# Performance work log

Measured on AMD Instinct MI355X. Metric: run time of the kernel, lower is better.

Reference implementation:

```python
"""One inference step (DEPTH layers) of a hybrid streaming encoder: parallel stick-breaking attention and HGRN2 branches merged by per-channel sigmoid gates, wrapped in a macaron pair of half-step SwiGLU FFNs, with 16 Hymba-style meta tokens prepended to every new stream.

Inputs:
  x_prompt      (BATCH, SEQ, D_MODEL)       first SEQ frames of BATCH new streams
  x_sample      (DEC_BATCH, DEC_SEQ, D_MODEL) next frames of DEC_BATCH running streams
  cache_sb_k/v  (DEPTH, DEC_BATCH, N_META + PAST_LEN, SB_HEADS, SB_HEAD_DIM) stick-breaking K/V rows: 16 pinned meta rows followed by the newest PAST_LEN frames
  state_hgrn    (DEPTH, DEC_BATCH, HG_HEADS, HG_HEAD_DIM, HG_HEAD_DIM) HGRN2 recurrent state
  + weights (see setup_inputs)
Returns the tuple
  (y_prompt       (BATCH, SEQ, D_MODEL),
   y_sample       (DEC_BATCH, DEC_SEQ, D_MODEL),
   prompt_sb_k    (DEPTH, BATCH, N_META + SEQ, SB_HEADS, SB_HEAD_DIM)   meta rows then frame rows,
   prompt_sb_v    (DEPTH, BATCH, N_META + SEQ, SB_HEADS, SB_HEAD_DIM),
   prompt_hgrn    (DEPTH, BATCH, HG_HEADS, HG_HEAD_DIM, HG_HEAD_DIM)  final state,
   sample_sb_k    (DEPTH, DEC_BATCH, DEC_SEQ, SB_HEADS, SB_HEAD_DIM)   new rows,
   sample_sb_v    (DEPTH, DEC_BATCH, DEC_SEQ, SB_HEADS, SB_HEAD_DIM),
   sample_hgrn    (DEPTH, DEC_BATCH, HG_HEADS, HG_HEAD_DIM, HG_HEAD_DIM) updated state)
"""
import jax, jax.numpy as jnp
from jax import lax
import numpy as np

D_MODEL = 1024
BATCH = 4
SEQ = 4096
DEPTH = 1
DEC_BATCH = 8
DEC_SEQ = 32
PAST_LEN = 2048

CHUNK = 64
N_META = 16
Q_BLOCK = 128
SB_HEADS = 8
SB_HEAD_DIM = 64
SB_WIDTH = SB_HEADS * SB_HEAD_DIM
HG_HEADS = 4
HG_HEAD_DIM = 128
HG_WIDTH = HG_HEADS * HG_HEAD_DIM
D_FF = 2816
EPS = 1e-6
IN_SPLITS = [SB_WIDTH, SB_WIDTH, SB_WIDTH, HG_WIDTH, HG_WIDTH, HG_WIDTH, HG_WIDTH, D_MODEL, D_MODEL]
N_IN = sum(IN_SPLITS)


def rmsnorm(x, g):
    xf = x.astype(jnp.float32)
    y = xf * lax.rsqrt(jnp.mean(xf * xf, axis=-1, keepdims=True) + EPS)
    return (y * g.astype(jnp.float32)).astype(x.dtype)


def half_ffn(x, g, w_gate, w_up, w_down):
    h = rmsnorm(x, g)
    return x + 0.5 * ((jax.nn.silu(h @ w_gate) * (h @ w_up)) @ w_down)


def sb_block(q, k, v, q_idx, k_idx):
    z = jnp.einsum('bqhd,bkhd->bhqk', q.astype(jnp.float32), k.astype(jnp.float32)) * (SB_HEAD_DIM ** -0.5)
    strict = k_idx[None, :] < q_idx[:, None]
    log_stay = jnp.where(strict, jax.nn.log_sigmoid(-z), 0.0)
    after = lax.cumsum(log_stay, axis=3, reverse=True) - log_stay
    a = jnp.where(strict, jnp.exp(jax.nn.log_sigmoid(z) + after), 0.0)
    return jnp.einsum('bhqk,bkhd->bqhd', a, v.astype(jnp.float32))


def sb_prompt(q, k, v):
    B, L, H, D = q.shape
    Lp = -(-L // Q_BLOCK) * Q_BLOCK
    pad = ((0, 0), (0, Lp - L), (0, 0), (0, 0))
    qp, kp, vp = jnp.pad(q, pad), jnp.pad(k, pad), jnp.pad(v, pad)
    n = Lp // Q_BLOCK
    qb = jnp.moveaxis(qp.reshape(B, n, Q_BLOCK, H, D), 1, 0)
    starts = jnp.arange(n, dtype=jnp.int32) * Q_BLOCK
    k_idx = jnp.arange(Lp, dtype=jnp.int32)
    out = lax.map(lambda a: sb_block(a[0], kp, vp, a[1] + jnp.arange(Q_BLOCK, dtype=jnp.int32), k_idx), (qb, starts))
    return jnp.moveaxis(out, 0, 1).reshape(B, Lp, H, D)[:, :L]


def hgrn_chunk(S, q, k, iv, logf):
    T = q.shape[1]
    b = jnp.cumsum(logf, axis=1)
    causal = jnp.arange(T)[:, None] >= jnp.arange(T)[None, :]
    diff = b[:, :, None] - b[:, None, :]
    decay = jnp.exp(jnp.where(causal[None, :, :, None, None], diff, -jnp.inf))
    scores = jnp.einsum('bthk,bshk,btshk->bhts', q, k, decay)
    o = jnp.einsum('bhts,bshv->bthv', scores, iv) + jnp.einsum('bthk,bhkv->bthv', q * jnp.exp(b), S)
    b_last = b[:, -1]
    S_new = jnp.exp(b_last)[..., None] * S + jnp.einsum('bshk,bshv->bhkv', k * jnp.exp(b_last[:, None] - b), iv)
    return o, S_new


def hgrn_prompt(q, k, iv, logf):
    B, L, H, K = q.shape
    V = iv.shape[-1]
    S0 = jnp.zeros((B, H, K, V), jnp.float32)
    o_meta, S = hgrn_chunk(S0, q[:, :N_META], k[:, :N_META], iv[:, :N_META], logf[:, :N_META])
    n = (L - N_META) // CHUNK
    blk = lambda a: jnp.moveaxis(a[:, N_META:].reshape(B, n, CHUNK, H, a.shape[-1]), 1, 0)

    def step(S, xs):
        o, S2 = hgrn_chunk(S, *xs)
        return S2, o

    S, outs = lax.scan(step, S, (blk(q), blk(k), blk(iv), blk(logf)))
    o_rest = jnp.moveaxis(outs, 0, 1).reshape(B, n * CHUNK, H, V)
    return jnp.concatenate([o_meta, o_rest], axis=1), S


def hgrn_lower_bounds(logits):
    p = jax.nn.softmax(logits.astype(jnp.float32), axis=0)
    return jnp.cumsum(p, axis=0) - p[0]


def setup_inputs(seed: int = 0) -> dict:
    key = jax.random.key(seed)
    ks = jax.random.split(key, 32)
    nrm = lambda k, s, sc: jax.random.normal(k, s, jnp.float32) * sc
    gain = lambda k, s: 1.0 + 0.02 * jax.random.normal(k, s, jnp.float32)
    L_cache = N_META + PAST_LEN
    return {
        'x_prompt': nrm(ks[0], (BATCH, SEQ, D_MODEL), 1.0),
        'x_sample': nrm(ks[1], (DEC_BATCH, DEC_SEQ, D_MODEL), 1.0),
        'cache_sb_k': nrm(ks[2], (DEPTH, DEC_BATCH, L_cache, SB_HEADS, SB_HEAD_DIM), 1.0),
        'cache_sb_v': nrm(ks[3], (DEPTH, DEC_BATCH, L_cache, SB_HEADS, SB_HEAD_DIM), 1.0),
        'state_hgrn': nrm(ks[4], (DEPTH, DEC_BATCH, HG_HEADS, HG_HEAD_DIM, HG_HEAD_DIM), 0.5),
        'meta_tokens': nrm(ks[5], (N_META, D_MODEL), 1.0),
        'ffn1_norm': gain(ks[6], (DEPTH, D_MODEL)),
        'ffn1_w_gate': nrm(ks[7], (DEPTH, D_MODEL, D_FF), D_MODEL ** -0.5),
        'ffn1_w_up': nrm(ks[8], (DEPTH, D_MODEL, D_FF), D_MODEL ** -0.5),
        'ffn1_w_down': nrm(ks[9], (DEPTH, D_FF, D_MODEL), D_FF ** -0.5),
        'mix_norm': gain(ks[10], (DEPTH, D_MODEL)),
        'w_in': nrm(ks[11], (DEPTH, D_MODEL, N_IN), D_MODEL ** -0.5),
        'b_gate': nrm(ks[12], (DEPTH, 2 * D_MODEL), 0.02),
        'hg_lb_logits': nrm(ks[13], (DEPTH + 1, HG_WIDTH), 0.1),
        'hg_out_norm': gain(ks[14], (DEPTH, HG_WIDTH)),
        'w_branch_a': nrm(ks[15], (DEPTH, SB_WIDTH, D_MODEL), SB_WIDTH ** -0.5),
        'w_branch_b': nrm(ks[16], (DEPTH, HG_WIDTH, D_MODEL), HG_WIDTH ** -0.5),
        'w_out': nrm(ks[17], (DEPTH, D_MODEL, D_MODEL), D_MODEL ** -0.5),
        'ffn2_norm': gain(ks[18], (DEPTH, D_MODEL)),
        'ffn2_w_gate': nrm(ks[19], (DEPTH, D_MODEL, D_FF), D_MODEL ** -0.5),
        'ffn2_w_up': nrm(ks[20], (DEPTH, D_MODEL, D_FF), D_MODEL ** -0.5),
        'ffn2_w_down': nrm(ks[21], (DEPTH, D_FF, D_MODEL), D_FF ** -0.5),
        'final_norm': gain(ks[22], (D_MODEL,)),
    }


def reference(x_prompt, x_sample, cache_sb_k, cache_sb_v, state_hgrn, meta_tokens,
              ffn1_norm, ffn1_w_gate, ffn1_w_up, ffn1_w_down, mix_norm, w_in, b_gate,
              hg_lb_logits, hg_out_norm, w_branch_a, w_branch_b, w_out,
              ffn2_norm, ffn2_w_gate, ffn2_w_up, ffn2_w_down, final_norm):
    lower = hgrn_lower_bounds(hg_lb_logits)
    split_at = np.cumsum(IN_SPLITS)[:-1].tolist()

    def pre_mix(x, l):
        x = half_ffn(x, ffn1_norm[l], ffn1_w_gate[l], ffn1_w_up[l], ffn1_w_down[l])
        h = rmsnorm(x, mix_norm[l])
        B, L, _ = h.shape
        qa, ka, va, zf, ih, qh, g, ga, gb = jnp.split(h @ w_in[l], split_at, axis=-1)
        heads_a = lambda a: a.reshape(B, L, SB_HEADS, SB_HEAD_DIM)
        heads_b = lambda a: a.astype(jnp.float32).reshape(B, L, HG_HEADS, HG_HEAD_DIM)
        lb = lower[l + 1]
        f = lb + (1.0 - lb) * jax.nn.sigmoid(zf.astype(jnp.float32))
        hg = (heads_b(qh), heads_b(1.0 - f), heads_b(ih), heads_b(jnp.log(f)))
        gates = jax.nn.sigmoid((jnp.concatenate([ga, gb], -1) + b_gate[l]).astype(jnp.float32))
        return x, (heads_a(qa), heads_a(ka), heads_a(va)), hg, g, gates

    def post_mix(x, l, oa, ob, g, gates):
        B, L, _ = x.shape
        on = ob * lax.rsqrt(jnp.mean(ob * ob, axis=-1, keepdims=True) + EPS) * hg_out_norm[l].astype(jnp.float32).reshape(HG_HEADS, HG_HEAD_DIM)
        ob = (on * jax.nn.silu(g.astype(jnp.float32).reshape(B, L, HG_HEADS, HG_HEAD_DIM))).reshape(B, L, HG_WIDTH).astype(x.dtype)
        oa = oa.reshape(B, L, SB_WIDTH).astype(x.dtype)
        gates = gates.astype(x.dtype)
        merged = gates[..., :D_MODEL] * (oa @ w_branch_a[l]) + gates[..., D_MODEL:] * (ob @ w_branch_b[l])
        x = x + merged @ w_out[l]
        return half_ffn(x, ffn2_norm[l], ffn2_w_gate[l], ffn2_w_up[l], ffn2_w_down[l])

    Bp = x_prompt.shape[0]
    xp = jnp.concatenate([jnp.broadcast_to(meta_tokens.astype(x_prompt.dtype)[None], (Bp, N_META, D_MODEL)), x_prompt], axis=1)
    pk, pv, ps = [], [], []
    for l in range(DEPTH):
        xp, (qa, ka, va), hg, g, gates = pre_mix(xp, l)
        oa = sb_prompt(qa, ka, va)
        ob, S = hgrn_prompt(*hg)
        xp = post_mix(xp, l, oa, ob, g, gates)
        pk.append(ka)
        pv.append(va)
        ps.append(S)
    y_prompt = rmsnorm(xp, final_norm)[:, N_META:]

    xs = x_sample
    T = xs.shape[1]
    Lc = cache_sb_k.shape[2]
    q_idx = Lc + jnp.arange(T, dtype=jnp.int32)
    k_idx = jnp.arange(Lc + T, dtype=jnp.int32)
    sk, sv, ss = [], [], []
    for l in range(DEPTH):
        xs, (qa, ka, va), hg, g, gates = pre_mix(xs, l)
        kk = jnp.concatenate([cache_sb_k[l], ka.astype(cache_sb_k.dtype)], axis=1)
        vv = jnp.concatenate([cache_sb_v[l], va.astype(cache_sb_v.dtype)], axis=1)
        oa = sb_block(qa, kk, vv, q_idx, k_idx)
        ob, S = hgrn_chunk(state_hgrn[l].astype(jnp.float32), *hg)
        xs = post_mix(xs, l, oa, ob, g, gates)
        sk.append(ka)
        sv.append(va)
        ss.append(S)
    y_sample = rmsnorm(xs, final_norm)

    return (y_prompt, y_sample, jnp.stack(pk), jnp.stack(pv), jnp.stack(ps), jnp.stack(sk), jnp.stack(sv), jnp.stack(ss))
```

## Files before the change

kernel.hip:

```cpp
#include <hip/hip_runtime.h>
#include <hip/hip_cooperative_groups.h>
#include <cstdio>
#include <cstdint>
namespace cg = cooperative_groups;
namespace pg8 {
#define PG8_LAS __attribute__((address_space(3)))
typedef unsigned short bf16_t;
typedef short bf16x8 __attribute__((ext_vector_type(8)));
typedef float f32x4 __attribute__((ext_vector_type(4)));
typedef unsigned u32x4 __attribute__((ext_vector_type(4)));
constexpr int BM = 256, BK = 64, HALF = 128, HTB = HALF * BK * 2  , STAGE_BYTES = 8 * HTB, NXCD = 8, WGM = 8;

__host__ __device__ __forceinline__ int lds_byte(int r, int c) { const int st = (r >> 4) * 2 + (c >> 5), rr = r & 15, cc = c & 31, ob = rr * 64 + cc * 2; return st * 1024 + (ob ^ (((ob >> 9) & 1) << 5)); }
__host__ __device__ __forceinline__ void stage_rc(int b, int& R, int& C) { const int st = b / 1024, sb = b % 1024, swz = sb ^ (((sb >> 9) & 1) << 5); R = (st >> 1) * 16 + swz / 64; C = (st & 1) * 32 + (swz % 64) / 2; }
__host__ __device__ __forceinline__ int perm32(int rho) { const int n = rho >> 4, i = rho & 15; return 8 * (i >> 2) + 4 * n + (i & 3); }

struct Unit { int pm, pn; };
struct Gemm { const bf16_t* A; const bf16_t* Bt; int M, N, K; };

struct StaticOrder {
    int nM, nN, nwg, G, c;
    __host__ __device__ void init(int M, int N, int G_, int c_) { nM = M / BM; nN = N / BM; nwg = nM * nN; G = G_; c = c_; }
    __host__ __device__ bool next(int i, Unit& u) const {
        const long L = (long)i * G + c; if (L >= nwg) return false;
        int wgid = (int)L; { const int q = nwg / NXCD, r = nwg % NXCD, xcd = wgid % NXCD, off = wgid / NXCD; wgid = (xcd < r ? xcd * (q + 1) : r * (q + 1) + (xcd - r) * q) + off; }
        const int nig = WGM * nN, gid = wgid / nig, fm = gid * WGM, gsz = (nM - fm) < WGM ? (nM - fm) : WGM;
        u.pm = fm + ((wgid % nig) % gsz); u.pn = (wgid % nig) / gsz; return true;
    }
    __device__ __forceinline__ void a_ready(const Unit&) const {}
    __device__ __forceinline__ void done(const Unit&) const {}
};

__device__ __forceinline__ unsigned cvt_pk_bf16(float lo, float hi) { unsigned r; asm volatile("v_cvt_pk_bf16_f32 %0, %1, %2" : "=v"(r) : "v"(lo), "v"(hi)); return r; }
template <class Epi, class Sched, bool ALIGN_EPI = false, bool SP2 = false>
__device__ __forceinline__ void gemm_phase(PG8_LAS unsigned char* lds, const Gemm g, const Sched S, const Epi E) {
    int tid_l = threadIdx.x; asm volatile("" : "+v"(tid_l)); const int tid = tid_l, wid = __builtin_amdgcn_readfirstlane(tid >> 6), lane = tid & 63, wr = wid >> 2, wc = wid & 3, fr = lane & 15, fq = lane >> 4;
    const int K = g.K, nt = K / BK;
    unsigned voffA[2], voffB[2];
#pragma unroll
    for (int i = 0; i < 2; ++i) { int R, C; stage_rc(tid * 16 + i * 8192, R, C); const int Rb = Epi::PERM ? ((R & ~31) + perm32(R & 31)) : R;
        voffA[i] = (unsigned)(R * K + C) * 2u; voffB[i] = (unsigned)(Rb * K + C) * 2u; }
    const size_t kstep = (size_t)(BK * 2);
    const size_t hstep = (size_t)HALF * K * 2;
    const size_t tstep = 2 * hstep;
    const unsigned ldsw = (unsigned)wid * 1024u;
    const int aoff = lds_byte(wr * 64 + fr, fq * 8), boff = lds_byte(wc * 32 + fr, fq * 8);
#define PG8_SA(b, h) (((b) * 2 + (h)) * HTB)
#define PG8_SB(b, h) ((4 + (b) * 2 + (h)) * HTB)
#define PG8_STAGE(bufoff, gbase, voff) do { _Pragma("unroll") for (int _i = 0; _i < 2; ++_i) \
        __builtin_amdgcn_global_load_lds((const unsigned*)((const char*)(gbase) + (voff)[_i]), (PG8_LAS unsigned*)(lds + (bufoff) + ldsw + _i * 8192), 16, 0, 0); } while (0)
#define PG8_LDA(dst, b, h) do { _Pragma("unroll") for (int m = 0; m < 4; ++m) _Pragma("unroll") for (int k = 0; k < 2; ++k) dst[m][k] = *(const PG8_LAS bf16x8*)(lds + PG8_SA(b, h) + aoff + m * 2048 + k * 1024); } while (0)
#define PG8_LDB(dst, b, h) do { _Pragma("unroll") for (int n = 0; n < 2; ++n) _Pragma("unroll") for (int k = 0; k < 2; ++k) dst[n][k] = *(const PG8_LAS bf16x8*)(lds + PG8_SB(b, h) + boff + n * 2048 + k * 1024); } while (0)
#define PG8_MMA(ai, bj, At, Bt) do { __builtin_amdgcn_s_setprio(1); _Pragma("unroll") for (int m = 0; m < 4; ++m) _Pragma("unroll") for (int n = 0; n < 2; ++n) _Pragma("unroll") for (int k = 0; k < 2; ++k) \
        acc[ai][bj][m][n] = __builtin_amdgcn_mfma_f32_16x16x32_bf16(Bt[n][k], At[m][k], acc[ai][bj][m][n], 0, 0, 0); __builtin_amdgcn_s_setprio(0); } while (0)
#define PG8_WAIT_V(n) asm volatile("s_waitcnt vmcnt(" #n ")" ::: "memory")
#define PG8_WAIT_L(n) asm volatile("s_waitcnt lgkmcnt(" #n ")" ::: "memory")
#define PG8_BAR __builtin_amdgcn_s_barrier()
#define PG8_SCHED __builtin_amdgcn_sched_barrier(0)
    Unit cur, nxt; int ui = 0;
    if (!S.next(0, cur)) return;
    f32x4 acc[2][2][4][2];
#pragma unroll
    for (int a = 0; a < 2; ++a)
#pragma unroll
        for (int b = 0; b < 2; ++b)
#pragma unroll
            for (int m = 0; m < 4; ++m)
#pragma unroll
                for (int n = 0; n < 2; ++n) acc[a][b][m][n] = (f32x4){0.f, 0.f, 0.f, 0.f};
    bf16x8 At[4][2], B0[2][2], B1[2][2];
    const char* cA = (const char*)g.A + (size_t)cur.pm * tstep; const char* cB = (const char*)g.Bt + (size_t)cur.pn * tstep;
    S.a_ready(cur);
    if constexpr (SP2) {
        PG8_STAGE(PG8_SB(0, 0), cB, voffB); PG8_STAGE(PG8_SB(0, 1), cB + hstep, voffB); PG8_STAGE(PG8_SA(0, 0), cA, voffA); PG8_STAGE(PG8_SA(0, 1), cA + hstep, voffA);
        if (wr == 1) PG8_BAR;
        PG8_WAIT_V(2); PG8_BAR;
        PG8_STAGE(PG8_SB(1, 0), cB + kstep, voffB); PG8_STAGE(PG8_SA(1, 0), cA + kstep, voffA); PG8_STAGE(PG8_SB(1, 1), cB + hstep + kstep, voffB);
        PG8_WAIT_V(6); PG8_BAR;
    } else {
        PG8_STAGE(PG8_SB(0, 0), cB, voffB); PG8_STAGE(PG8_SA(0, 0), cA, voffA); PG8_STAGE(PG8_SB(0, 1), cB + hstep, voffB); PG8_STAGE(PG8_SA(0, 1), cA + hstep, voffA);
        if (wr == 1) PG8_BAR;
        PG8_WAIT_V(4); PG8_BAR;
        PG8_STAGE(PG8_SB(1, 0), cB + kstep, voffB); PG8_STAGE(PG8_SA(1, 0), cA + kstep, voffA); PG8_STAGE(PG8_SB(1, 1), cB + hstep + kstep, voffB);
        PG8_WAIT_V(6); PG8_BAR;
    }
    for (;;) {
        const bool has_next = S.next(ui + 1, nxt);
        const char* nA = has_next ? (const char*)g.A + (size_t)nxt.pm * tstep : cA; const char* nB = has_next ? (const char*)g.Bt + (size_t)nxt.pn * tstep : cB;
        for (int t = 0; t < nt; t += 2) {
            const bool last = (t == nt - 2);
            const char* a1 = cA + (size_t)(t + 1) * kstep;
            const char* a2 = last ? nA : cA + (size_t)(t + 2) * kstep; const char* b2 = last ? nB : cB + (size_t)(t + 2) * kstep;
            const char* a3 = a2 + kstep; const char* b3 = b2 + kstep;
            if (last && has_next) S.a_ready(nxt);
            if constexpr (SP2) {
            PG8_LDB(B0, 0, 0); PG8_LDB(B1, 0, 1); PG8_SCHED; PG8_LDA(At, 0, 0); PG8_STAGE(PG8_SA(1, 1), a1 + hstep, voffA);
            PG8_WAIT_V(8); PG8_WAIT_L(0); PG8_BAR; PG8_MMA(0, 0, At, B0); PG8_MMA(0, 1, At, B1); PG8_BAR; PG8_SCHED;
            PG8_LDA(At, 0, 1); PG8_STAGE(PG8_SB(0, 0), b2, voffB); PG8_STAGE(PG8_SB(0, 1), b2 + hstep, voffB); PG8_STAGE(PG8_SA(0, 0), a2, voffA);
            PG8_WAIT_V(8); PG8_WAIT_L(0); PG8_BAR; PG8_MMA(1, 0, At, B0); PG8_MMA(1, 1, At, B1); PG8_BAR; PG8_SCHED;
            PG8_LDB(B0, 1, 0); PG8_LDB(B1, 1, 1); PG8_SCHED; PG8_LDA(At, 1, 0); PG8_STAGE(PG8_SA(0, 1), a2 + hstep, voffA);
            PG8_WAIT_V(8); PG8_WAIT_L(0); PG8_BAR; PG8_MMA(0, 0, At, B0); PG8_MMA(0, 1, At, B1); PG8_BAR; PG8_SCHED;
            PG8_LDA(At, 1, 1); PG8_STAGE(PG8_SB(1, 0), b3, voffB); PG8_STAGE(PG8_SB(1, 1), b3 + hstep, voffB); PG8_STAGE(PG8_SA(1, 0), a3, voffA);
            PG8_WAIT_V(8); PG8_WAIT_L(0); PG8_BAR; PG8_MMA(1, 0, At, B0); PG8_MMA(1, 1, At, B1); PG8_BAR; PG8_SCHED;
            } else {
            PG8_LDB(B0, 0, 0); PG8_SCHED; PG8_LDA(At, 0, 0); PG8_STAGE(PG8_SA(1, 1), a1 + hstep, voffA);
            PG8_WAIT_L(8); PG8_BAR; PG8_WAIT_L(0); PG8_MMA(0, 0, At, B0); PG8_BAR; PG8_SCHED;
            PG8_LDB(B1, 0, 1); PG8_STAGE(PG8_SB(0, 0), b2, voffB);
            PG8_BAR; PG8_WAIT_L(0); PG8_MMA(0, 1, At, B1); PG8_BAR;
            PG8_LDA(At, 0, 1); PG8_STAGE(PG8_SA(0, 0), a2, voffA);
            PG8_BAR; PG8_WAIT_L(0); PG8_MMA(1, 0, At, B0); PG8_BAR; PG8_SCHED;
            PG8_STAGE(PG8_SB(0, 1), b2 + hstep, voffB);
            PG8_WAIT_V(6); PG8_BAR; PG8_MMA(1, 1, At, B1); PG8_BAR;
            PG8_LDB(B0, 1, 0); PG8_SCHED; PG8_LDA(At, 1, 0); PG8_STAGE(PG8_SA(0, 1), a2 + hstep, voffA);
            PG8_WAIT_L(8); PG8_BAR; PG8_WAIT_L(0); PG8_MMA(0, 0, At, B0); PG8_BAR; PG8_SCHED;
            PG8_LDB(B1, 1, 1); PG8_STAGE(PG8_SB(1, 0), b3, voffB);
            PG8_BAR; PG8_WAIT_L(0); PG8_MMA(0, 1, At, B1); PG8_BAR;
            PG8_LDA(At, 1, 1); PG8_STAGE(PG8_SA(1, 0), a3, voffA);
            PG8_BAR; PG8_WAIT_L(0); PG8_MMA(1, 0, At, B0); PG8_BAR; PG8_SCHED;
            PG8_STAGE(PG8_SB(1, 1), b3 + hstep, voffB);
            PG8_WAIT_V(6); PG8_BAR; PG8_MMA(1, 1, At, B1); PG8_BAR;
            }
        }
        if constexpr (ALIGN_EPI) { if (wr == 0) PG8_BAR; }
        if constexpr (!Epi::AFTER_DRAIN) { E(acc, cur, wr, wc, fr, fq); S.done(cur); }
        if (!has_next) break;
#pragma unroll
        for (int a = 0; a < 2; ++a)
#pragma unroll
            for (int b = 0; b < 2; ++b)
#pragma unroll
                for (int m = 0; m < 4; ++m)
#pragma unroll
                    for (int n = 0; n < 2; ++n) acc[a][b][m][n] = (f32x4){0.f, 0.f, 0.f, 0.f};
        cur = nxt; cA = nA; cB = nB; ++ui;
        if constexpr (ALIGN_EPI) { if (wr == 1) PG8_BAR; }
    }
    PG8_WAIT_V(0);
    if constexpr (!ALIGN_EPI) { if (wr == 0) PG8_BAR; }
    PG8_BAR;
    if constexpr (Epi::AFTER_DRAIN) { E.fused(acc, cur, wr, wc, fr, fq, lds, wid, lane); S.done(cur); }
#undef PG8_SA
#undef PG8_SB
#undef PG8_STAGE
#undef PG8_LDA
#undef PG8_LDB
#undef PG8_MMA
#undef PG8_WAIT_V
#undef PG8_WAIT_L
#undef PG8_BAR
#undef PG8_SCHED
}
}

#define LAS __attribute__((address_space(3)))
typedef unsigned short bf16;
typedef float f32x4 __attribute__((ext_vector_type(4)));
typedef float f32x16 __attribute__((ext_vector_type(16)));
typedef short bf16x8 __attribute__((ext_vector_type(8)));
typedef unsigned u32x4 __attribute__((ext_vector_type(4)));
typedef unsigned u32x2 __attribute__((ext_vector_type(2)));
typedef float f32x2 __attribute__((ext_vector_type(2)));
using pg8::cvt_pk_bf16;

constexpr int NWAVES = 8, NTHREADS = 512;
constexpr int D = 1024, FF = 2816, NIN = 5632;
constexpr int MP = 16384;
constexpr int MS = 256;
constexpr int MO = MP + MS;
constexpr int MX = MO + 16;
constexpr int MPAD = 16896;
constexpr int LP = 4112;
constexpr int LC = 2064;
constexpr float EPS = 1e-6f;
constexpr float LOG2E = 1.4426950408889634f;
constexpr float QSCALE = 0.125f * LOG2E;
constexpr float SB_EXIT = 152.0f;

constexpr size_t O_YP = 0, O_YS = 16777216, O_PK = 17039360, O_PV = 25460736, O_PH = 33882112, O_SK = 34144256, O_SV = 34275328, O_SH = 34406400;
constexpr size_t WS_WGU1 = 0, WS_WD1 = 11534336, WS_WIN = 17301504, WS_WA = 28835840, WS_WB = 29884416, WS_WOUT = 30932992, WS_WGU2 = 33030144, WS_WD2 = 44564480;
constexpr size_t WS_SS = 50331648, SS_BYTES = (size_t)MPAD * 16 * 4;
constexpr size_t WS_XN = 54657024, WS_ACT = 89260032;
constexpr size_t WS_KKH = 184418304, WS_QB = 201719808, WS_QH = 219021312, WS_IVTP = 236322816, WS_IVTS = 253165568, WS_END = 253689856;
constexpr size_t WS_GA = WS_ACT, WS_GB = WS_ACT + 34603008, WS_SG = WS_ACT + 69206016;
constexpr int LDS_BYTES = 147456;
constexpr size_t WS_CTL = 253689856, CTL_BYTES = 16384;
constexpr int LDS_BARST = 131072 + 64;

struct Args { const float* in[23]; float* out; unsigned char* ws; };
typedef const Args __attribute__((address_space(4)))* ArgsP;
__device__ __forceinline__ ArgsP argsp() { ArgsP p = (ArgsP)__builtin_amdgcn_kernarg_segment_ptr(); asm volatile("" : "+s"(p)); return p; }
enum { I_XP = 0, I_XS, I_CK, I_CV, I_ST, I_META, I_N1, I_WG1, I_WU1, I_WD1, I_NMIX, I_WIN, I_BG, I_LB, I_HGN, I_WA, I_WB, I_WOUT, I_N2, I_WG2, I_WU2, I_WD2, I_NF };

__device__ __forceinline__ float wave_sum(float v) {
#pragma unroll
    for (int o = 1; o < 64; o <<= 1) v += __shfl_xor(v, o);
    return v;
}
__device__ __forceinline__ float ex2(float x) { return __builtin_amdgcn_exp2f(x); }
__device__ __forceinline__ float lg2(float x) { return __builtin_amdgcn_logf(x); }
__device__ __forceinline__ float sigmoidf_(float x) { return 1.0f / (1.0f + ex2(-x * LOG2E)); }
__device__ __forceinline__ float rstd_from_ss(const float* ss, int r) {
    const f32x4* p = (const f32x4*)(ss + (size_t)r * 16);
    f32x4 a = p[0], b = p[1], c = p[2], d = p[3];
    float s = ((a.x + a.y) + (a.z + a.w)) + ((b.x + b.y) + (b.z + b.w)) + ((c.x + c.y) + (c.z + c.w)) + ((d.x + d.y) + (d.z + d.w));
    return rsqrtf(s * (1.0f / 1024.0f) + EPS);
}
__device__ __forceinline__ const float* xin_row(ArgsP A, int r) {
    if (r < MP) return A->in[I_XP] + (size_t)r * D;
    if (r < MO) return A->in[I_XS] + (size_t)(r - MP) * D;
    if (r < MX) return A->in[I_META] + (size_t)(r - MO) * D;
    return nullptr;
}

__device__ __forceinline__ void p0_transpose_item(const float* W, int K, int N, bf16* WT, int il, LAS float* scr, int item, int lane) {
    const int nblk = N / 32, kb = item / nblk, nb = item % nblk, k0 = 64 * kb, n0 = 32 * nb;
#pragma unroll 8
    for (int i = 0; i < 32; ++i) { const int kk = 2 * i + (lane >> 5); scr[kk * 33 + (lane & 31)] = W[(size_t)(k0 + kk) * N + n0 + (lane & 31)]; }
    asm volatile("s_waitcnt lgkmcnt(0)" ::: "memory");
    const int rbase = il == 0 ? n0 : ((n0 >> 7) * 256 + (n0 & 127) + (il == 2 ? 128 : 0));
    const int c = lane & 7;
#pragma unroll
    for (int j = 0; j < 4; ++j) { const int n = (lane >> 3) + 8 * j; const LAS float* s = scr + (8 * c) * 33 + n;
        u32x4 o; o.x = cvt_pk_bf16(s[0 * 33], s[1 * 33]); o.y = cvt_pk_bf16(s[2 * 33], s[3 * 33]); o.z = cvt_pk_bf16(s[4 * 33], s[5 * 33]); o.w = cvt_pk_bf16(s[6 * 33], s[7 * 33]);
        *(u32x4*)(WT + (size_t)(rbase + n) * K + k0 + 8 * c) = o; }
    asm volatile("s_waitcnt lgkmcnt(0)" ::: "memory");
}
__device__ __forceinline__ void p0_weights(ArgsP A, LAS unsigned char* lds, int wave, int lane, int gw, int NGW, bool late) {
    LAS float* scr = (LAS float*)(lds + wave * 16384);
    unsigned char* ws = A->ws;
    constexpr int I_GU = (D / 64) * (FF / 32), I_DN = (FF / 64) * (D / 32), I_IN = (D / 64) * (NIN / 32), I_BR = (512 / 64) * (D / 32), I_OU = (D / 64) * (D / 32);
    constexpr int N_EARLY = 2 * I_GU + I_DN + I_IN, N_LATE = 2 * I_BR + I_OU + 2 * I_GU + I_DN;
    if (!late) {
        for (int it = gw; it < N_EARLY; it += NGW) {
            int r = it;
            if (r < I_GU) { p0_transpose_item(A->in[I_WG1], D, FF, (bf16*)(ws + WS_WGU1), 1, scr, r, lane); continue; } r -= I_GU;
            if (r < I_GU) { p0_transpose_item(A->in[I_WU1], D, FF, (bf16*)(ws + WS_WGU1), 2, scr, r, lane); continue; } r -= I_GU;
            if (r < I_DN) { p0_transpose_item(A->in[I_WD1], FF, D, (bf16*)(ws + WS_WD1), 0, scr, r, lane); continue; } r -= I_DN;
// ... 8 lines not shown
            if (r < I_GU) { p0_transpose_item(A->in[I_WG2], D, FF, (bf16*)(ws + WS_WGU2), 1, scr, r, lane); continue; } r -= I_GU;
            if (r < I_GU) { p0_transpose_item(A->in[I_WU2], D, FF, (bf16*)(ws + WS_WGU2), 2, scr, r, lane); continue; } r -= I_GU;
            p0_transpose_item(A->in[I_WD2], FF, D, (bf16*)(ws + WS_WD2), 0, scr, r, lane);
        }
    }
}
__device__ __forceinline__ void p0_phase(ArgsP A, LAS unsigned char* lds, int wave, int lane) {
    const int G = gridDim.x, gw = blockIdx.x * NWAVES + wave, NGW = G * NWAVES;
    unsigned char* ws = A->ws;
    p0_weights(A, lds, wave, lane, gw, NGW, false);
    bf16* XN = (bf16*)(ws + WS_XN); float* SS0 = (float*)(ws + WS_SS);
    const f32x4* g1 = (const f32x4*)A->in[I_N1] + lane;
    for (int m = gw; m < MPAD; m += NGW) {
        const float* xr = xin_row(A, m);
        unsigned long long* o8 = (unsigned long long*)(XN + (size_t)m * D) + lane;
        float s = 0.f;
        if (xr) {
            const f32x4* x4 = (const f32x4*)xr + lane;
#pragma unroll
            for (int j = 0; j < 4; ++j) { f32x4 v = x4[64 * j]; const f32x4 g = g1[64 * j]; s += (v.x * v.x + v.y * v.y) + (v.z * v.z + v.w * v.w);
                o8[64 * j] = (unsigned long long)cvt_pk_bf16(v.x * g.x, v.y * g.y) | ((unsigned long long)cvt_pk_bf16(v.z * g.z, v.w * g.w) << 32); }
        } else {
#pragma unroll
            for (int j = 0; j < 4; ++j) o8[64 * j] = 0ull;
        }
        s = wave_sum(s);
        if (lane < 16) SS0[(size_t)m * 16 + lane] = lane == 0 ? s : 0.f;
    }
}

struct EpiSwiGLU {
    static constexpr bool PERM = true, AFTER_DRAIN = false;
    bf16* act; const float* ss;
    __device__ __forceinline__ void operator()(const f32x4 (&acc)[2][2][4][2], const pg8::Unit& u, int wr, int wc, int fr, int fq) const {
        const int col0 = u.pn * 128 + wc * 32 + 8 * fq;
#pragma unroll
        for (int ai = 0; ai < 2; ++ai)
#pragma unroll
            for (int m = 0; m < 4; ++m) {
                const int r = u.pm * 256 + ai * 128 + wr * 64 + m * 16 + fr;
                const float rs = rstd_from_ss(ss, r);
                float o[8];
#pragma unroll
                for (int n = 0; n < 2; ++n)
#pragma unroll
                    for (int e = 0; e < 4; ++e) { const float g = acc[ai][0][m][n][e] * rs, up = acc[ai][1][m][n][e] * rs; o[4 * n + e] = g * up / (1.0f + ex2(-g * LOG2E)); }
                u32x4 w; w.x = cvt_pk_bf16(o[0], o[1]); w.y = cvt_pk_bf16(o[2], o[3]); w.z = cvt_pk_bf16(o[4], o[5]); w.w = cvt_pk_bf16(o[6], o[7]);
                *(u32x4*)(act + (size_t)r * FF + col0) = w;
            }
    }
};
template <int SRC_INPUTS, int HALF_SCALE, int HAS_XN> struct EpiResid {
    static constexpr bool PERM = false, AFTER_DRAIN = false;
    const float* xp; const float* xs; const float* xm; float* X; bf16* XN; const float* gnext; float* ss;
    __device__ __forceinline__ void operator()(const f32x4 (&acc)[2][2][4][2], const pg8::Unit& u, int wr, int wc, int fr, int fq) const {
        const int col0 = u.pn * 256 + wc * 32 + 4 * fq;
#pragma unroll
        for (int ai = 0; ai < 2; ++ai)
#pragma unroll
            for (int m = 0; m < 4; ++m) {
                const int r = u.pm * 256 + ai * 128 + wr * 64 + m * 16 + fr;
                const float* srow = SRC_INPUTS ? (r < MP ? xp + (size_t)r * D : (r < MO ? xs + (size_t)(r - MP) * D : (r < MX ? xm + (size_t)(r - MO) * D : nullptr))) : (X + (size_t)r * D);
                float s = 0.f;
#pragma unroll
                for (int bj = 0; bj < 2; ++bj)
#pragma unroll
                    for (int n = 0; n < 2; ++n) {
                        const int c = col0 + bj * 128 + n * 16;
                        f32x4 v = acc[ai][bj][m][n] * (HALF_SCALE ? 0.5f : 1.0f);
                        if (srow) v += *(const f32x4*)(srow + c);
                        s += (v.x * v.x + v.y * v.y) + (v.z * v.z + v.w * v.w);
                        if (r < MO) *(f32x4*)(X + (size_t)r * D + c) = v;
                        if (HAS_XN) { const f32x4 g = *(const f32x4*)(gnext + c); u32x2 w; w.x = cvt_pk_bf16(v.x * g.x, v.y * g.y); w.y = cvt_pk_bf16(v.z * g.z, v.w * g.w); *(u32x2*)(XN + (size_t)r * D + c) = w; }
                    }
                s += __shfl_xor(s, 16); s += __shfl_xor(s, 32);
                if (fq == 0) ss[(size_t)r * 16 + u.pn * 4 + wc] = s;
            }
    }
};
struct EpiWin {
    static constexpr bool PERM = false, AFTER_DRAIN = false;
    unsigned char* ws; float* out; const float* lbp; const float* bgp; const float* ss;
    template <int TYPE> __device__ __forceinline__ void run(const f32x4 (&acc)[2][2][4][2], const pg8::Unit& u, int wr, int wc, int fr, int fq, int cbase) const {
        const int col0 = u.pn * 256 + wc * 32 + 4 * fq - cbase;
#pragma unroll
        for (int ai = 0; ai < 2; ++ai)
#pragma unroll
            for (int m = 0; m < 4; ++m) {
                const int r = u.pm * 256 + ai * 128 + wr * 64 + m * 16 + fr;
                const int rlim = (TYPE == 0 || TYPE >= 6) ? MO : MX;
                if (r < rlim) {
                const float rs = rstd_from_ss(ss, r);
#pragma unroll
                for (int bj = 0; bj < 2; ++bj)
#pragma unroll
                    for (int n = 0; n < 2; ++n) {
                        const int cc = col0 + bj * 128 + n * 16;
                        const f32x4 v = acc[ai][bj][m][n] * rs;
                        if (TYPE == 0) {
                            u32x2 w; w.x = cvt_pk_bf16(v.x * QSCALE, v.y * QSCALE); w.y = cvt_pk_bf16(v.z * QSCALE, v.w * QSCALE); *(u32x2*)((bf16*)(ws + WS_QB) + (size_t)r * 512 + cc) = w;
                        } else if (TYPE == 1 || TYPE == 2) {
                            const size_t ob = TYPE == 2 ? O_PV : O_PK, os = TYPE == 2 ? O_SV : O_SK;
                            if (r < MP) { const int b = r >> 12, t = r & 4095; *(f32x4*)(out + ob + ((size_t)(b * LP + 16 + t)) * 512 + cc) = v; }
                            else if (r < MO) { *(f32x4*)(out + os + (size_t)(r - MP) * 512 + cc) = v; }
                            else { const int mm = r - MO;
#pragma unroll
                                for (int b = 0; b < 4; ++b) *(f32x4*)(out + ob + ((size_t)(b * LP + mm)) * 512 + cc) = v; }
                        } else if (TYPE == 3) {
                            const f32x4 l0 = *(const f32x4*)(lbp + cc), l1 = *(const f32x4*)(lbp + 512 + cc);
                            _Float16 h[4];
#pragma unroll
                            for (int e = 0; e < 4; ++e) { const float oml = 1.0f / (1.0f + ex2((l1[e] - l0[e]) * LOG2E));
                                h[e] = (_Float16)(oml / (1.0f + ex2(v[e] * LOG2E))); }
                            u32x2 w; w.x = (unsigned)__builtin_bit_cast(unsigned short, h[0]) | ((unsigned)__builtin_bit_cast(unsigned short, h[1]) << 16);
                            w.y = (unsigned)__builtin_bit_cast(unsigned short, h[2]) | ((unsigned)__builtin_bit_cast(unsigned short, h[3]) << 16);
                            *(u32x2*)((unsigned short*)(ws + WS_KKH) + (size_t)r * 512 + cc) = w;
                        } else if (TYPE == 4) {
                            const int h = cc >> 7, vv = cc & 127;
                            const unsigned w01 = cvt_pk_bf16(v.x, v.y), w23 = cvt_pk_bf16(v.z, v.w);
                            const bf16 e0 = (bf16)(w01 & 0xffffu), e1 = (bf16)(w01 >> 16), e2 = (bf16)(w23 & 0xffffu), e3 = (bf16)(w23 >> 16);
                            if (r < MP) { const int b = r >> 12, t = r & 4095; bf16* p = (bf16*)(ws + WS_IVTP) + ((size_t)((b * 4 + h) * 128 + vv)) * LP + 16 + t; p[0] = e0; p[LP] = e1; p[2 * LP] = e2; p[3 * LP] = e3; }
                            else if (r < MO) { const int s = (r - MP) >> 5, t = (r - MP) & 31; bf16* p = (bf16*)(ws + WS_IVTS) + ((size_t)((s * 4 + h) * 128 + vv)) * 64 + t; p[0] = e0; p[64] = e1; p[128] = e2; p[192] = e3; }
                            else { const int mm = r - MO;
#pragma unroll
                                for (int b = 0; b < 4; ++b) { bf16* p = (bf16*)(ws + WS_IVTP) + ((size_t)((b * 4 + h) * 128 + vv)) * LP + mm; p[0] = e0; p[LP] = e1; p[2 * LP] = e2; p[3 * LP] = e3; } }
                        } else if (TYPE == 5) {
                            u32x2 w; w.x = cvt_pk_bf16(v.x, v.y); w.y = cvt_pk_bf16(v.z, v.w); *(u32x2*)((bf16*)(ws + WS_QH) + (size_t)r * 512 + cc) = w;
                        } else if (TYPE == 6) {
                            float o[4];
#pragma unroll
                            for (int e = 0; e < 4; ++e) o[e] = v[e] / (1.0f + ex2(-v[e] * LOG2E));
                            u32x2 w; w.x = cvt_pk_bf16(o[0], o[1]); w.y = cvt_pk_bf16(o[2], o[3]); *(u32x2*)((bf16*)(ws + WS_SG) + (size_t)r * 512 + cc) = w;
// ... 360 lines not shown
            __builtin_amdgcn_fence(__ATOMIC_ACQUIRE, "agent");
            xb_add(&bar[XB_XGEN(b.x)], 1u);
            asm volatile("s_waitcnt vmcnt(0)" ::: "memory");
        } else {
            XB_SPIN(xb_ld(&bar[XB_XGEN(b.x)]) == gen, bar);
            __builtin_amdgcn_fence(__ATOMIC_ACQUIRE, "agent");
            asm volatile("s_waitcnt vmcnt(0)" ::: "memory");
        }
    }
    __syncthreads();
}

__global__ void __launch_bounds__(NTHREADS, 2) mega_fwd(Args Aunused) {
    extern __shared__ __attribute__((aligned(16))) unsigned char lds_raw[];
    LAS unsigned char* lds = (LAS unsigned char*)lds_raw;
    cg::grid_group grid = cg::this_grid();
#define GRID_SYNC_CG() do { asm volatile("s_waitcnt vmcnt(0)" ::: "memory"); grid.sync(); \
        if (threadIdx.x < 64) { __builtin_amdgcn_fence(__ATOMIC_ACQUIRE, "agent"); asm volatile("s_waitcnt vmcnt(0)" ::: "memory"); } __syncthreads(); } while (0)
#define GRID_SYNC() xcd_barrier(xbar)
    if (threadIdx.x < 2) ((volatile LAS unsigned*)(lds + LDS_BARST))[threadIdx.x] = 0u;
    __syncthreads();
    const XcdBarrier xbar = xcd_barrier_post((unsigned*)(argsp()->ws + WS_CTL), (volatile LAS unsigned*)(lds + LDS_BARST));
#define TIDL ({ int t_ = threadIdx.x; asm volatile("" : "+v"(t_)); t_; })
#define LANE (tid & 63)
#define WAVE (__builtin_amdgcn_readfirstlane(tid >> 6))
#define GX ((int)gridDim.x)
#define BX ((int)blockIdx.x)
#define SSP(A, i) ((float*)((A)->ws + WS_SS + (size_t)(i) * SS_BYTES))

#ifndef REP_P0
#define REP_P0 1
#endif
#ifndef REP_P1
#define REP_P1 1
#endif
#ifndef REP_P2
#define REP_P2 1
#endif
#ifndef REP_SYNC
#define REP_SYNC 0
#endif
    for (int rep = 0; rep < REP_P0; ++rep) {
    { const int tid = TIDL; p0_phase(argsp(), lds, WAVE, LANE); }
    if (argsp()->out == nullptr) GRID_SYNC_CG();
    GRID_SYNC();
    }
    for (int rep = 0; rep < REP_SYNC; ++rep) GRID_SYNC();
    for (int rep = 0; rep < REP_P1; ++rep) {
    { ArgsP A = argsp(); unsigned char* ws = A->ws; pg8::Gemm g{(const bf16*)(ws + WS_XN), (const bf16*)(ws + WS_WGU1), MPAD, 2 * FF, D}; pg8::StaticOrder S; S.init(MPAD, 2 * FF, GX, BX); EpiSwiGLU E{(bf16*)(ws + WS_ACT), SSP(A, 0)};
      pg8::gemm_phase<EpiSwiGLU, pg8::StaticOrder, true, true>(lds, g, S, E); }
    GRID_SYNC();
    }
    for (int rep = 0; rep < REP_P2; ++rep) {
    { ArgsP A = argsp(); unsigned char* ws = A->ws; pg8::Gemm g{(const bf16*)(ws + WS_ACT), (const bf16*)(ws + WS_WD1), MPAD, D, FF}; pg8::StaticOrder S; S.init(MPAD, D, GX, BX);
      EpiResid<1, 1, 1> E{A->in[I_XP], A->in[I_XS], A->in[I_META], A->out, (bf16*)(ws + WS_XN), A->in[I_NMIX], SSP(A, 1)};
      pg8::gemm_phase<EpiResid<1, 1, 1>, pg8::StaticOrder, true, true>(lds, g, S, E); }
    GRID_SYNC();
    }
#ifndef REP_P3
#define REP_P3 1
#endif
#ifndef REP_P34
#define REP_P34 1
#endif
    for (int rep34 = 0; rep34 < REP_P34; ++rep34) {
    for (int rep3 = 0; rep3 < REP_P3; ++rep3) {
    { ArgsP A = argsp(); unsigned char* ws = A->ws; pg8::Gemm g{(const bf16*)(ws + WS_XN), (const bf16*)(ws + WS_WIN), MPAD, NIN, D}; pg8::StaticOrder S; S.init(MPAD, NIN, GX, BX); EpiWin E{ws, A->out, A->in[I_LB], A->in[I_BG], SSP(A, 1)};
      pg8::gemm_phase<EpiWin, pg8::StaticOrder, true, true>(lds, g, S, E); }
    GRID_SYNC();
    }
#ifdef REP_PREP
    { const int tid = TIDL; for (int it = BX; it < NPREP; it += GX) hgrn_prep<false>(argsp(), lds, it, tid); }
#endif
    { const int tid = TIDL; for (int it = BX; it < NPREP; it += GX) hgrn_prep<true>(argsp(), lds, it, tid); }
    GRID_SYNC();
    {
        const int G = GX, bx = BX; const int tid = TIDL;
        const int abase = G > 48 ? 48 : 0, na = G - abase;
#ifdef REP_SCAN
        for (int it = bx; it < 48; it += G) hgrn_scan<false>(argsp(), lds, it, tid);
#endif
        for (int it = bx; it < 48; it += G) hgrn_scan<true>(argsp(), lds, it, tid);
#ifdef REP_ATT
        if (bx >= abase) for (int it = (bx - abase) * NWAVES + WAVE; it < 4160; it += na * NWAVES) attn_item<false>(argsp(), it, LANE);
#endif
        if (bx >= abase) { for (int it = (bx - abase) * NWAVES + WAVE; it < 4160; it += na * NWAVES) attn_item<true>(argsp(), it, LANE);
            p0_weights(argsp(), lds, WAVE, LANE, (bx - abase) * NWAVES + WAVE, na * NWAVES, true); }
    }
    GRID_SYNC();
    { const int tid = TIDL; hgrn_finalize(argsp(), BX * NWAVES + WAVE, GX * NWAVES, LANE); }
    GRID_SYNC();
    }
    { ArgsP A = argsp(); unsigned char* ws = A->ws; pg8::Gemm g{(const bf16*)(ws + WS_QB), (const bf16*)(ws + WS_WA), MO, D, 512}; pg8::StaticOrder S; S.init(MO, D, GX, BX); EpiMerge<0> E{(bf16*)(ws + WS_GA), (const bf16*)(ws + WS_GB)};
      pg8::gemm_phase<EpiMerge<0>, pg8::StaticOrder, true, true>(lds, g, S, E); }
    __threadfence(); __syncthreads();
    { ArgsP A = argsp(); unsigned char* ws = A->ws; pg8::Gemm g{(const bf16*)(ws + WS_SG), (const bf16*)(ws + WS_WB), MO, D, 512}; pg8::StaticOrder S; S.init(MO, D, GX, BX); EpiMerge<1> E{(bf16*)(ws + WS_GA), (const bf16*)(ws + WS_GB)};
      pg8::gemm_phase<EpiMerge<1>, pg8::StaticOrder, true, true>(lds, g, S, E); }
    GRID_SYNC();
    { ArgsP A = argsp(); unsigned char* ws = A->ws; pg8::Gemm g{(const bf16*)(ws + WS_GA), (const bf16*)(ws + WS_WOUT), MO, D, D}; pg8::StaticOrder S; S.init(MO, D, GX, BX);
      EpiResid<0, 0, 1> E{nullptr, nullptr, nullptr, A->out, (bf16*)(ws + WS_XN), A->in[I_N2], SSP(A, 2)};
      pg8::gemm_phase<EpiResid<0, 0, 1>, pg8::StaticOrder, true, true>(lds, g, S, E); }
    GRID_SYNC();
    { ArgsP A = argsp(); unsigned char* ws = A->ws; pg8::Gemm g{(const bf16*)(ws + WS_XN), (const bf16*)(ws + WS_WGU2), MO, 2 * FF, D}; pg8::StaticOrder S; S.init(MO, 2 * FF, GX, BX); EpiSwiGLU E{(bf16*)(ws + WS_ACT), SSP(A, 2)};
      pg8::gemm_phase<EpiSwiGLU, pg8::StaticOrder, true, true>(lds, g, S, E); }
    GRID_SYNC();
    { ArgsP A = argsp(); unsigned char* ws = A->ws; pg8::Gemm g{(const bf16*)(ws + WS_ACT), (const bf16*)(ws + WS_WD2), MO, D, FF}; pg8::StaticOrder S; S.init(MO, D, GX, BX);
      EpiResid<0, 1, 0> E{nullptr, nullptr, nullptr, A->out, nullptr, nullptr, SSP(A, 3)};
      pg8::gemm_phase<EpiResid<0, 1, 0>, pg8::StaticOrder, true, true>(lds, g, S, E); }
    GRID_SYNC();
    {
        const int tid = TIDL; ArgsP A = argsp(); float* X = A->out; const float* SS3 = SSP(A, 3);
        const int gw = BX * NWAVES + WAVE, NGW = GX * NWAVES; const f32x4* gf = (const f32x4*)A->in[I_NF] + LANE;
        for (int m = gw; m < MO; m += NGW) { const float rs = rstd_from_ss(SS3, m); f32x4* x4 = (f32x4*)(X + (size_t)m * D) + LANE;
#pragma unroll
            for (int j = 0; j < 4; ++j) { f32x4 v = x4[64 * j]; const f32x4 gg = gf[64 * j]; x4[64 * j] = v * rs * gg; } }
    }
}

extern "C" void kernel_launch(void* const* d_in, const int* in_sizes, int n_in, void* d_out, int out_size, void* d_ws, size_t ws_size, hipStream_t stream) {
    static int grid = 0;
    if (grid == 0) {
        if (n_in != 23 || ws_size < WS_CTL + CTL_BYTES || out_size != 34930688) { fprintf(stderr, "kernel_launch: unexpected problem shape (n_in %d, out %d, ws %zu)\n", n_in, out_size, ws_size); grid = -1; return; }
        int dev = 0, cus = 0, per_cu = 0;
        hipGetDevice(&dev); hipDeviceGetAttribute(&cus, hipDeviceAttributeMultiprocessorCount, dev);
        hipFuncSetAttribute((const void*)mega_fwd, hipFuncAttributeMaxDynamicSharedMemorySize, LDS_BYTES);
        hipOccupancyMaxActiveBlocksPerMultiprocessor(&per_cu, (const void*)mega_fwd, NTHREADS, LDS_BYTES);
        if (per_cu < 1) { fprintf(stderr, "kernel_launch: occupancy query returned %d\n", per_cu); per_cu = 1; }
        (void)hipGetLastError();
        grid = cus * per_cu;
    }
    if (grid < 0) return;
    if (hipMemsetAsync((char*)d_ws + WS_CTL, 0, CTL_BYTES, stream) != hipSuccess) { fprintf(stderr, "kernel_launch: memset of barrier words failed\n"); return; }
    Args a{};
    for (int i = 0; i < 23; ++i) a.in[i] = (const float*)d_in[i];
    a.out = (float*)d_out; a.ws = (unsigned char*)d_ws;
    void* args[] = {&a};
    hipError_t e = hipLaunchCooperativeKernel((const void*)mega_fwd, dim3(grid), dim3(NTHREADS), args, LDS_BYTES, stream);
    if (e != hipSuccess) fprintf(stderr, "cooperative launch failed: %s (grid %d)\n", hipGetErrorString(e), grid);
}
```

Before: 1.540 ms.

## Split-K the tail row tiles of the FFN down-projection GEMMs

The two down-projection GEMMs (K=2816) now run the main row tiles as before, then split the leftover sample/meta row tiles along K into 11 chunks of 256. Each chunk writes fp32 partials to a workspace slab, and a new grid-synced finish pass reduces the partials, adds the residual, computes sum-of-squares and writes the normalized bf16 input. The aim is to spread the small tail work across more workgroups so fewer CUs sit idle in the last wave. In exchange it adds an extra grid sync, slab traffic and a reduction pass. A REP_P7 repeat wrapper is also added for profiling.

```diff
diff --git a/kernel.hip b/kernel.hip
--- a/kernel.hip
+++ b/kernel.hip
@@ -15,7 +15,7 @@
 __host__ __device__ __forceinline__ void stage_rc(int b, int& R, int& C) { const int st = b / 1024, sb = b % 1024, swz = sb ^ (((sb >> 9) & 1) << 5); R = (st >> 1) * 16 + swz / 64; C = (st & 1) * 32 + (swz % 64) / 2; }
 __host__ __device__ __forceinline__ int perm32(int rho) { const int n = rho >> 4, i = rho & 15; return 8 * (i >> 2) + 4 * n + (i & 3); }
 
-struct Unit { int pm, pn; };
+struct Unit { int pm, pn, kc; };
 struct Gemm { const bf16_t* A; const bf16_t* Bt; int M, N, K; };
 
 struct StaticOrder {
@@ -25,13 +25,23 @@
         const long L = (long)i * G + c; if (L >= nwg) return false;
         int wgid = (int)L; { const int q = nwg / NXCD, r = nwg % NXCD, xcd = wgid % NXCD, off = wgid / NXCD; wgid = (xcd < r ? xcd * (q + 1) : r * (q + 1) + (xcd - r) * q) + off; }
         const int nig = WGM * nN, gid = wgid / nig, fm = gid * WGM, gsz = (nM - fm) < WGM ? (nM - fm) : WGM;
-        u.pm = fm + ((wgid % nig) % gsz); u.pn = (wgid % nig) / gsz; return true;
+        u.pm = fm + ((wgid % nig) % gsz); u.pn = (wgid % nig) / gsz; u.kc = -1; return true;
     }
     __device__ __forceinline__ void a_ready(const Unit&) const {}
     __device__ __forceinline__ void done(const Unit&) const {}
 };
 
 __device__ __forceinline__ unsigned cvt_pk_bf16(float lo, float hi) { unsigned r; asm volatile("v_cvt_pk_bf16_f32 %0, %1, %2" : "=v"(r) : "v"(lo), "v"(hi)); return r; }
+struct TailOrder {
+    StaticOrder so; int nmini, nkc, G, c;
+    __host__ __device__ void init(int Mmain, int N, int G_, int c_, int nextra, int nkc_) { so.init(Mmain, N, G_, c_); G = G_; c = c_; nkc = nkc_; nmini = nextra * so.nN * nkc_; }
+    __host__ __device__ bool next(int i, Unit& u) const {
+        const int cm = c < so.nwg ? (so.nwg - c + G - 1) / G : 0; if (i < cm) return so.next(i, u);
+        const int j = (i - cm) * G + c; if (j >= nmini) return false;
+        u.kc = j % nkc; u.pn = (j / nkc) % so.nN; u.pm = so.nM + j / (nkc * so.nN); return true; }
+    __device__ __forceinline__ void a_ready(const Unit&) const {}
+    __device__ __forceinline__ void done(const Unit&) const {}
+};
 template <class Epi, class Sched, bool ALIGN_EPI = false, bool SP2 = false>
 __device__ __forceinline__ void gemm_phase(PG8_LAS unsigned char* lds, const Gemm g, const Sched S, const Epi E) {
     int tid_l = threadIdx.x; asm volatile("" : "+v"(tid_l)); const int tid = tid_l, wid = __builtin_amdgcn_readfirstlane(tid >> 6), lane = tid & 63, wr = wid >> 2, wc = wid & 3, fr = lane & 15, fq = lane >> 4;
@@ -57,7 +67,7 @@
 #define PG8_WAIT_L(n) asm volatile("s_waitcnt lgkmcnt(" #n ")" ::: "memory")
 #define PG8_BAR __builtin_amdgcn_s_barrier()
 #define PG8_SCHED __builtin_amdgcn_sched_barrier(0)
-    Unit cur, nxt; int ui = 0;
+    Unit cur, nxt; nxt.pm = 0; nxt.pn = 0; nxt.kc = -1; int ui = 0;
     if (!S.next(0, cur)) return;
     f32x4 acc[2][2][4][2];
 #pragma unroll
@@ -69,7 +79,7 @@
 #pragma unroll
                 for (int n = 0; n < 2; ++n) acc[a][b][m][n] = (f32x4){0.f, 0.f, 0.f, 0.f};
     bf16x8 At[4][2], B0[2][2], B1[2][2];
-    const char* cA = (const char*)g.A + (size_t)cur.pm * tstep; const char* cB = (const char*)g.Bt + (size_t)cur.pn * tstep;
+    const char* cA = (const char*)g.A + (size_t)cur.pm * tstep + (cur.kc < 0 ? 0 : cur.kc * 512); const char* cB = (const char*)g.Bt + (size_t)cur.pn * tstep + (cur.kc < 0 ? 0 : cur.kc * 512);
     S.a_ready(cur);
     if constexpr (SP2) {
         PG8_STAGE(PG8_SB(0, 0), cB, voffB); PG8_STAGE(PG8_SB(0, 1), cB + hstep, voffB); PG8_STAGE(PG8_SA(0, 0), cA, voffA); PG8_STAGE(PG8_SA(0, 1), cA + hstep, voffA);
@@ -86,9 +96,11 @@
     }
     for (;;) {
         const bool has_next = S.next(ui + 1, nxt);
-        const char* nA = has_next ? (const char*)g.A + (size_t)nxt.pm * tstep : cA; const char* nB = has_next ? (const char*)g.Bt + (size_t)nxt.pn * tstep : cB;
-        for (int t = 0; t < nt; t += 2) {
-            const bool last = (t == nt - 2);
+        const int nk0 = nxt.kc < 0 ? 0 : nxt.kc * 512;
+        const char* nA = has_next ? (const char*)g.A + (size_t)nxt.pm * tstep + nk0 : cA; const char* nB = has_next ? (const char*)g.Bt + (size_t)nxt.pn * tstep + nk0 : cB;
+        const int unt = cur.kc < 0 ? nt : 4;
+        for (int t = 0; t < unt; t += 2) {
+            const bool last = (t == unt - 2);
             const char* a1 = cA + (size_t)(t + 1) * kstep;
             const char* a2 = last ? nA : cA + (size_t)(t + 2) * kstep; const char* b2 = last ? nB : cB + (size_t)(t + 2) * kstep;
             const char* a3 = a2 + kstep; const char* b3 = b2 + kstep;
@@ -183,6 +195,7 @@
 constexpr size_t WS_KKH = 184418304, WS_QB = 201719808, WS_QH = 219021312, WS_IVTP = 236322816, WS_IVTS = 253165568, WS_END = 253689856;
 constexpr size_t WS_GA = WS_ACT, WS_GB = WS_ACT + 34603008, WS_SG = WS_ACT + 69206016;
 constexpr int LDS_BYTES = 147456;
+constexpr size_t WS_SLAB = 219021312;
 constexpr size_t WS_CTL = 253689856, CTL_BYTES = 16384;
 constexpr int LDS_BARST = 131072 + 64;
 
@@ -297,9 +310,21 @@
 };
 template <int SRC_INPUTS, int HALF_SCALE, int HAS_XN> struct EpiResid {
     static constexpr bool PERM = false, AFTER_DRAIN = false;
-    const float* xp; const float* xs; const float* xm; float* X; bf16* XN; const float* gnext; float* ss;
+    const float* xp; const float* xs; const float* xm; float* X; bf16* XN; const float* gnext; float* ss; float* slab; int ntile, pm0;
     __device__ __forceinline__ void operator()(const f32x4 (&acc)[2][2][4][2], const pg8::Unit& u, int wr, int wc, int fr, int fq) const {
         const int col0 = u.pn * 256 + wc * 32 + 4 * fq;
+        if (u.kc >= 0) {
+            float* sl = slab + ((size_t)(u.kc * ntile + (u.pm - pm0)) * 256) * 1024;
+#pragma unroll
+            for (int ai = 0; ai < 2; ++ai)
+#pragma unroll
+                for (int m = 0; m < 4; ++m)
+#pragma unroll
+                    for (int bj = 0; bj < 2; ++bj)
+#pragma unroll
+                        for (int n = 0; n < 2; ++n) *(f32x4*)(sl + (size_t)(ai * 128 + wr * 64 + m * 16 + fr) * 1024 + col0 + bj * 128 + n * 16) = acc[ai][bj][m][n];
+            return;
+        }
 #pragma unroll
         for (int ai = 0; ai < 2; ++ai)
 #pragma unroll
@@ -323,6 +348,21 @@
             }
     }
 };
+template <int SRC_INPUTS, int HALF_SCALE, int HAS_XN> __device__ __forceinline__ void resid_finish(const float* xp, const float* xs, const float* xm, float* X, bf16* XN, const float* gnext, float* ss,
+                                                                                                   const float* slab, int nkc, int ntile, int nrows, int gw, int ngw, int lane) {
+    for (int rr = gw; rr < nrows; rr += ngw) { const int r = MP + rr;
+        const float* srow = SRC_INPUTS ? (r < MO ? xs + (size_t)(r - MP) * D : xm + (size_t)(r - MO) * D) : (X + (size_t)r * D);
+        float s = 0.f;
+#pragma unroll
+        for (int j = 0; j < 4; ++j) { const int c = 4 * lane + 256 * j; f32x4 a = {0.f, 0.f, 0.f, 0.f};
+            for (int kc = 0; kc < nkc; ++kc) a += *(const f32x4*)(slab + ((size_t)kc * ntile * 256 + rr) * 1024 + c);
+            f32x4 v = a * (HALF_SCALE ? 0.5f : 1.0f) + *(const f32x4*)(srow + c);
+            s += (v.x * v.x + v.y * v.y) + (v.z * v.z + v.w * v.w);
+            if (r < MO) *(f32x4*)(X + (size_t)r * D + c) = v;
+            if (HAS_XN) { const f32x4 g = *(const f32x4*)(gnext + c); u32x2 w; w.x = cvt_pk_bf16(v.x * g.x, v.y * g.y); w.y = cvt_pk_bf16(v.z * g.z, v.w * g.w); *(u32x2*)(XN + (size_t)r * D + c) = w; } }
+        s = wave_sum(s);
+        if (lane < 16) ss[(size_t)r * 16 + lane] = lane == 0 ? s : 0.f; }
+}
 struct EpiWin {
     static constexpr bool PERM = false, AFTER_DRAIN = false;
     unsigned char* ws; float* out; const float* lbp; const float* bgp; const float* ss;
@@ -789,9 +829,12 @@
     GRID_SYNC();
     }
     for (int rep = 0; rep < REP_P2; ++rep) {
-    { ArgsP A = argsp(); unsigned char* ws = A->ws; pg8::Gemm g{(const bf16*)(ws + WS_ACT), (const bf16*)(ws + WS_WD1), MPAD, D, FF}; pg8::StaticOrder S; S.init(MPAD, D, GX, BX);
-      EpiResid<1, 1, 1> E{A->in[I_XP], A->in[I_XS], A->in[I_META], A->out, (bf16*)(ws + WS_XN), A->in[I_NMIX], SSP(A, 1)};
-      pg8::gemm_phase<EpiResid<1, 1, 1>, pg8::StaticOrder, true, true>(lds, g, S, E); }
+    { ArgsP A = argsp(); unsigned char* ws = A->ws; pg8::Gemm g{(const bf16*)(ws + WS_ACT), (const bf16*)(ws + WS_WD1), MPAD, D, FF}; pg8::TailOrder S; S.init(MP, D, GX, BX, 2, 11);
+      EpiResid<1, 1, 1> E{A->in[I_XP], A->in[I_XS], A->in[I_META], A->out, (bf16*)(ws + WS_XN), A->in[I_NMIX], SSP(A, 1), (float*)(ws + WS_SLAB), 2, 64};
+      pg8::gemm_phase<EpiResid<1, 1, 1>, pg8::TailOrder, true, true>(lds, g, S, E); }
+    GRID_SYNC();
+    { const int tid = TIDL; ArgsP A = argsp(); unsigned char* ws = A->ws;
+      resid_finish<1, 1, 1>(A->in[I_XP], A->in[I_XS], A->in[I_META], A->out, (bf16*)(ws + WS_XN), A->in[I_NMIX], SSP(A, 1), (const float*)(ws + WS_SLAB), 11, 2, 272, BX * NWAVES + WAVE, GX * NWAVES, LANE); }
     GRID_SYNC();
     }
 #ifndef REP_P3
@@ -835,15 +878,23 @@
       pg8::gemm_phase<EpiMerge<1>, pg8::StaticOrder, true, true>(lds, g, S, E); }
     GRID_SYNC();
     { ArgsP A = argsp(); unsigned char* ws = A->ws; pg8::Gemm g{(const bf16*)(ws + WS_GA), (const bf16*)(ws + WS_WOUT), MO, D, D}; pg8::StaticOrder S; S.init(MO, D, GX, BX);
-      EpiResid<0, 0, 1> E{nullptr, nullptr, nullptr, A->out, (bf16*)(ws + WS_XN), A->in[I_N2], SSP(A, 2)};
+      EpiResid<0, 0, 1> E{nullptr, nullptr, nullptr, A->out, (bf16*)(ws + WS_XN), A->in[I_N2], SSP(A, 2), nullptr, 0, 0};
       pg8::gemm_phase<EpiResid<0, 0, 1>, pg8::StaticOrder, true, true>(lds, g, S, E); }
     GRID_SYNC();
+#ifndef REP_P7
+#define REP_P7 1
+#endif
+    for (int rep = 0; rep < REP_P7; ++rep) {
     { ArgsP A = argsp(); unsigned char* ws = A->ws; pg8::Gemm g{(const bf16*)(ws + WS_XN), (const bf16*)(ws + WS_WGU2), MO, 2 * FF, D}; pg8::StaticOrder S; S.init(MO, 2 * FF, GX, BX); EpiSwiGLU E{(bf16*)(ws + WS_ACT), SSP(A, 2)};
       pg8::gemm_phase<EpiSwiGLU, pg8::StaticOrder, true, true>(lds, g, S, E); }
     GRID_SYNC();
-    { ArgsP A = argsp(); unsigned char* ws = A->ws; pg8::Gemm g{(const bf16*)(ws + WS_ACT), (const bf16*)(ws + WS_WD2), MO, D, FF}; pg8::StaticOrder S; S.init(MO, D, GX, BX);
-      EpiResid<0, 1, 0> E{nullptr, nullptr, nullptr, A->out, nullptr, nullptr, SSP(A, 3)};
-      pg8::gemm_phase<EpiResid<0, 1, 0>, pg8::StaticOrder, true, true>(lds, g, S, E); }
+    }
+    { ArgsP A = argsp(); unsigned char* ws = A->ws; pg8::Gemm g{(const bf16*)(ws + WS_ACT), (const bf16*)(ws + WS_WD2), MO, D, FF}; pg8::TailOrder S; S.init(MP, D, GX, BX, 1, 11);
+      EpiResid<0, 1, 0> E{nullptr, nullptr, nullptr, A->out, nullptr, nullptr, SSP(A, 3), (float*)(ws + WS_SLAB), 1, 64};
+      pg8::gemm_phase<EpiResid<0, 1, 0>, pg8::TailOrder, true, true>(lds, g, S, E); }
+    GRID_SYNC();
+    { const int tid = TIDL; ArgsP A = argsp(); unsigned char* ws = A->ws;
+      resid_finish<0, 1, 0>(nullptr, nullptr, nullptr, A->out, nullptr, nullptr, SSP(A, 3), (const float*)(ws + WS_SLAB), 11, 1, 256, BX * NWAVES + WAVE, GX * NWAVES, LANE); }
     GRID_SYNC();
     {
         const int tid = TIDL; ArgsP A = argsp(); float* X = A->out; const float* SS3 = SSP(A, 3);
```

Measured after the change: 1.476 ms. 4.2% less time.
